# Performance work log

Measured on AMD Instinct MI355X. Metric: run time of the kernel, lower is better.

Reference implementation:

```python
"""Hybrid bidirectional encoder layer with two parallel token mixers on one normalised input.

Branch A: order-2 Hyena bidirectional long convolution. Filters are implicit and two-sided,
applied via FFT with zero padding to 2L, between gates taken from centred width-3 convolved
projections.
Branch B: LongNet-style dilated sliding-window attention. There are three head groups with
(window, dilation) = (128,1), (512,4), (2048,16). Keys are gathered by stride (residue-class
subsequences) into banded blocks. Logits get QK-norm and a shared T5 relative bias. The group
outputs are combined with weights proportional to their softmax denominators.

The branches are projected to D_MODEL, merged by per-channel sigmoid gates and passed through
one output projection with a residual. A squared-ReLU MLP sub-layer follows.

The same weights are applied to two request batches.
Inputs:  x_prompt (BATCH, SEQ, D_MODEL), x_sample (DEC_BATCH, DEC_SEQ, D_MODEL), weights.
Outputs: (y_prompt (BATCH, SEQ, D_MODEL), y_sample (DEC_BATCH, DEC_SEQ, D_MODEL)).
"""
import math, functools
import jax, jax.numpy as jnp
from jax import lax

D_MODEL = 1024
BATCH = 32
SEQ = 2048
DEPTH = 1
DEC_BATCH = 1
DEC_SEQ = 16384

HEAD_DIM = 128
HEADS_PER_GROUP = 4
DILATION_GROUPS = ((128, 1), (512, 4), (2048, 16))
N_GROUPS = len(DILATION_GROUPS)
N_ATTN_HEADS = N_GROUPS * HEADS_PER_GROUP
ATTN_WIDTH = N_ATTN_HEADS * HEAD_DIM
ATTN_OUT_WIDTH = HEADS_PER_GROUP * HEAD_DIM
BAND_BLOCK = 64
N_BUCKETS = 32
MAX_DISTANCE = 1024
HYENA_WIDTH = D_MODEL
HYENA_ORDER = 2
SHORT_CONV = 3
FILTER_BANDS = 16
FILTER_EMB_DIM = 2 * FILTER_BANDS + 1
FILTER_HIDDEN = 64
N_FILTER_CH = HYENA_ORDER * 2 * HYENA_WIDTH
FILTER_OUT_SCALE = 0.02
DECAY_TARGET = 1e-2
FAST_DECAY_PCT = 0.3
SLOW_DECAY_PCT = 1.5
N_BRANCHES = 2
D_FF = 4 * D_MODEL
IN_WIDTH = 3 * ATTN_WIDTH + (HYENA_ORDER + 1) * HYENA_WIDTH + N_BRANCHES * D_MODEL
NORM_EPS = 1e-6
MASK_VALUE = -1e30


def rms_norm(x, g):
    xf = x.astype(jnp.float32)
    y = xf * lax.rsqrt(jnp.mean(xf * xf, axis=-1, keepdims=True) + NORM_EPS)
    return (y * g.astype(jnp.float32)).astype(x.dtype)


def t5_bucket(rel):
    nb = N_BUCKETS // 2
    max_exact = nb // 2
    side = jnp.where(rel > 0, nb, 0)
    n = jnp.abs(rel)
    nf = jnp.maximum(n, 1).astype(jnp.float32)
    large = max_exact + (jnp.log(nf / max_exact) / math.log(MAX_DISTANCE / max_exact)
                         * (nb - max_exact)).astype(jnp.int32)
    large = jnp.minimum(large, nb - 1)
    return side + jnp.where(n < max_exact, n, large)


def dilated_band_attention(q, k, v, bias_table, dil, radius):
    B, L, G, hd = q.shape
    M = L // dil
    nblk = -(-M // BAND_BLOCK)
    Mp = nblk * BAND_BLOCK

    def to_sub(t):
        return t.reshape(B, M, dil, G, hd).transpose(0, 2, 1, 3, 4)

    def windows(t):
        tp = jnp.pad(t, ((0, 0), (0, 0), (BAND_BLOCK, Mp - M + BAND_BLOCK), (0, 0), (0, 0)))
        tp = tp.reshape(B, dil, nblk + 2, BAND_BLOCK, G, hd)
        return jnp.concatenate([tp[:, :, :-2], tp[:, :, 1:-1], tp[:, :, 2:]], axis=3)

    qs = jnp.pad(to_sub(q), ((0, 0), (0, 0), (0, Mp - M), (0, 0), (0, 0)))
    qb = qs.reshape(B, dil, nblk, BAND_BLOCK, G, hd)
    kw = windows(to_sub(k))
    vw = windows(to_sub(v))

    scores = jnp.einsum('bdnqgh,bdnkgh->bdngqk', qb, kw,
                        preferred_element_type=jnp.float32) * (HEAD_DIM ** -0.5)
    qi = jnp.arange(BAND_BLOCK)[:, None]
    kj = jnp.arange(3 * BAND_BLOCK)[None, :]
    delta = kj - BAND_BLOCK - qi
    bias = bias_table[t5_bucket(delta * dil)].astype(jnp.float32)
    bias = bias.transpose(2, 0, 1)
    key_m = jnp.arange(nblk)[:, None, None] * BAND_BLOCK - BAND_BLOCK + kj[None]
    valid = (jnp.abs(delta) <= radius)[None] & (key_m >= 0) & (key_m < M)
    scores = jnp.where(valid[:, None], scores + bias, MASK_VALUE)

    mx = jnp.max(scores, axis=-1, keepdims=True)
    p = jnp.exp(scores - mx)
    den = jnp.sum(p, axis=-1, keepdims=True)
    out = jnp.einsum('bdngqk,bdnkgh->bdnqgh', (p / den).astype(v.dtype), vw)
    lse = (mx + jnp.log(den))[..., 0]

    out = out.reshape(B, dil, Mp, G, hd)[:, :, :M].transpose(0, 2, 1, 3, 4).reshape(B, L, G, hd)
    lse = lse.transpose(0, 1, 2, 4, 3).reshape(B, dil, Mp, G)[:, :, :M]
    lse = lse.transpose(0, 2, 1, 3).reshape(B, L, G)
    return out.astype(jnp.float32), lse


def short_conv3(u, w, b):
    up = jnp.pad(u, ((0, 0), (1, 1), (0, 0)))
    return up[:, :-2] * w[0] + up[:, 1:-1] * w[1] + up[:, 2:] * w[2] + b


def hyena_filters(L, w1, b1, w2, b2, w3, b3, w4, freq):
    f32 = jnp.float32
    t = jnp.linspace(0.0, 1.0, L, dtype=f32)[:, None]
    ang = 2.0 * math.pi * jnp.arange(L, dtype=f32)[:, None] / L
    bands = jnp.linspace(1e-4, FILTER_BANDS - 1, FILTER_BANDS, dtype=f32)[None, :]
    z = jnp.concatenate([t, jnp.cos(bands * ang), -jnp.sin(bands * ang)], axis=-1)
    fr = freq.astype(f32)
    h = jnp.sin(fr * (z @ w1.astype(f32) + b1.astype(f32)))
    h = jnp.sin(fr * (h @ w2.astype(f32) + b2.astype(f32)))
    h = jnp.sin(fr * (h @ w3.astype(f32) + b3.astype(f32)))
    h = (h @ w4.astype(f32)).reshape(L, HYENA_ORDER, 2, HYENA_WIDTH)
    min_decay = math.log(DECAY_TARGET) / SLOW_DECAY_PCT
    max_decay = math.log(DECAY_TARGET) / FAST_DECAY_PCT
    deltas = jnp.linspace(min_decay, max_decay, HYENA_WIDTH, dtype=f32)
    decay = jnp.exp(-t * jnp.abs(deltas)[None, :])
    return h * decay[:, None, None, :]


def bidir_long_conv(z, h_fwd, h_bwd, skip):
    L = z.shape[1]
    k2 = jnp.concatenate([h_fwd, jnp.zeros_like(h_fwd[:1]), h_bwd[:0:-1]], axis=0)
    zf = z.astype(jnp.float32)
    spec = jnp.fft.rfft(zf, n=2 * L, axis=1) * jnp.fft.rfft(k2, axis=0)[None]
    y = jnp.fft.irfft(spec, n=2 * L, axis=1)[:, :L]
    return (y + zf * skip.astype(jnp.float32)).astype(z.dtype)


def encoder_layer(x, rel_bias, g_mix, w_in, g_q, g_k, w_attn_branch, w_short, b_short,
                  filt_w1, filt_b1, filt_w2, filt_b2, filt_w3, filt_b3, filt_w4, filt_freq,
                  filt_skip, w_hyena_branch, w_out, g_mlp, w_ff1, w_ff2):
    B, L, _ = x.shape
    h = rms_norm(x, g_mix)
    proj = h @ w_in
    q, k, v, hy, gate_logits = jnp.split(
        proj, [ATTN_WIDTH, 2 * ATTN_WIDTH, 3 * ATTN_WIDTH,
               3 * ATTN_WIDTH + (HYENA_ORDER + 1) * HYENA_WIDTH], axis=-1)

    q = rms_norm(q.reshape(B, L, N_ATTN_HEADS, HEAD_DIM), g_q)
    k = rms_norm(k.reshape(B, L, N_ATTN_HEADS, HEAD_DIM), g_k)
    v = v.reshape(B, L, N_ATTN_HEADS, HEAD_DIM)
    outs, lses = [], []
    for gi, (window, dil) in enumerate(DILATION_GROUPS):
        hs = slice(gi * HEADS_PER_GROUP, (gi + 1) * HEADS_PER_GROUP)
        o, s = dilated_band_attention(q[:, :, hs], k[:, :, hs], v[:, :, hs],
                                      rel_bias[:, hs], dil, window // (2 * dil))
        outs.append(o)
        lses.append(s)
    wgt = jax.nn.softmax(jnp.stack(lses, axis=2), axis=2)
    attn = jnp.einsum('blngh,blng->blgh', jnp.stack(outs, axis=2), wgt)
    attn_branch = attn.reshape(B, L, ATTN_OUT_WIDTH).astype(x.dtype) @ w_attn_branch

    hy = short_conv3(hy, w_short, b_short)
    z, *hy_gates = jnp.split(hy, HYENA_ORDER + 1, axis=-1)
    filt = hyena_filters(L, filt_w1, filt_b1, filt_w2, filt_b2, filt_w3, filt_b3, filt_w4, filt_freq)
    for n in range(HYENA_ORDER):
        z = hy_gates[n] * bidir_long_conv(z, filt[:, n, 0], filt[:, n, 1], filt_skip[n])
    hyena_branch = z @ w_hyena_branch

    g_attn, g_hyena = jnp.split(gate_logits, N_BRANCHES, axis=-1)
    merged = jax.nn.sigmoid(g_attn) * attn_branch + jax.nn.sigmoid(g_hyena) * hyena_branch
    x = x + merged @ w_out

    hm = rms_norm(x, g_mlp)
    return x + jnp.square(jax.nn.relu(hm @ w_ff1)) @ w_ff2


def setup_inputs(seed: int = 0) -> dict:
    key = jax.random.key(seed)
    ks = jax.random.split(key, 32)

    def nrm(k, shape, scale):
        return jax.random.normal(k, shape, jnp.float32) * scale

    HW = HYENA_WIDTH
    return {
        'x_prompt': nrm(ks[0], (BATCH, SEQ, D_MODEL), 1.0),
        'x_sample': nrm(ks[1], (DEC_BATCH, DEC_SEQ, D_MODEL), 1.0),
        'rel_bias': nrm(ks[2], (N_BUCKETS, N_ATTN_HEADS), 0.1),
        'g_mix': 1.0 + nrm(ks[3], (DEPTH, D_MODEL), 0.1),
        'w_in': nrm(ks[4], (DEPTH, D_MODEL, IN_WIDTH), D_MODEL ** -0.5),
        'g_q': 1.0 + nrm(ks[5], (DEPTH, HEAD_DIM), 0.1),
        'g_k': 1.0 + nrm(ks[6], (DEPTH, HEAD_DIM), 0.1),
        'w_attn_branch': nrm(ks[7], (DEPTH, ATTN_OUT_WIDTH, D_MODEL), ATTN_OUT_WIDTH ** -0.5),
        'w_short': nrm(ks[8], (DEPTH, SHORT_CONV, (HYENA_ORDER + 1) * HW), SHORT_CONV ** -0.5),
        'b_short': nrm(ks[9], (DEPTH, (HYENA_ORDER + 1) * HW), 0.02),
        'filt_w1': nrm(ks[10], (DEPTH, FILTER_EMB_DIM, FILTER_HIDDEN), FILTER_EMB_DIM ** -0.5),
        'filt_b1': nrm(ks[11], (DEPTH, FILTER_HIDDEN), 0.1),
        'filt_w2': nrm(ks[12], (DEPTH, FILTER_HIDDEN, FILTER_HIDDEN), FILTER_HIDDEN ** -0.5),
        'filt_b2': nrm(ks[13], (DEPTH, FILTER_HIDDEN), 0.1),
        'filt_w3': nrm(ks[14], (DEPTH, FILTER_HIDDEN, FILTER_HIDDEN), FILTER_HIDDEN ** -0.5),
        'filt_b3': nrm(ks[15], (DEPTH, FILTER_HIDDEN), 0.1),
        'filt_w4': nrm(ks[16], (DEPTH, FILTER_HIDDEN, N_FILTER_CH), FILTER_OUT_SCALE * FILTER_HIDDEN ** -0.5),
        'filt_freq': 1.0 + nrm(ks[17], (DEPTH, FILTER_HIDDEN), 0.1),
        'filt_skip': 1.0 + nrm(ks[18], (DEPTH, HYENA_ORDER, HW), 0.1),
        'w_hyena_branch': nrm(ks[19], (DEPTH, HW, D_MODEL), HW ** -0.5),
        'w_out': nrm(ks[20], (DEPTH, D_MODEL, D_MODEL), D_MODEL ** -0.5),
        'g_mlp': 1.0 + nrm(ks[21], (DEPTH, D_MODEL), 0.1),
        'w_ff1': nrm(ks[22], (DEPTH, D_MODEL, D_FF), D_MODEL ** -0.5),
        'w_ff2': nrm(ks[23], (DEPTH, D_FF, D_MODEL), D_FF ** -0.5),
    }


def reference(x_prompt, x_sample, rel_bias, g_mix, w_in, g_q, g_k, w_attn_branch, w_short,
              b_short, filt_w1, filt_b1, filt_w2, filt_b2, filt_w3, filt_b3, filt_w4,
              filt_freq, filt_skip, w_hyena_branch, w_out, g_mlp, w_ff1, w_ff2):
    y_prompt = x_prompt
    y_sample = x_sample
    for l in range(DEPTH):
        layer = functools.partial(
            encoder_layer, rel_bias=rel_bias, g_mix=g_mix[l], w_in=w_in[l], g_q=g_q[l],
            g_k=g_k[l], w_attn_branch=w_attn_branch[l], w_short=w_short[l],
            b_short=b_short[l], filt_w1=filt_w1[l], filt_b1=filt_b1[l], filt_w2=filt_w2[l],
            filt_b2=filt_b2[l], filt_w3=filt_w3[l], filt_b3=filt_b3[l], filt_w4=filt_w4[l],
            filt_freq=filt_freq[l], filt_skip=filt_skip[l],
            w_hyena_branch=w_hyena_branch[l], w_out=w_out[l], g_mlp=g_mlp[l],
            w_ff1=w_ff1[l], w_ff2=w_ff2[l])
        y_prompt = layer(y_prompt)
        y_sample = layer(y_sample)
    return (y_prompt, y_sample)
```

## Files before the change

kernel.hip:

```cpp
#include <hip/hip_runtime.h>
#include <hip/hip_cooperative_groups.h>
#include <cstdio>
namespace cg = cooperative_groups;

#define LAS __attribute__((address_space(3)))
#define GAS __attribute__((address_space(1)))
typedef unsigned short u16;
typedef short bf16x8 __attribute__((ext_vector_type(8)));
typedef short s16x4 __attribute__((ext_vector_type(4)));
typedef float f32x4 __attribute__((ext_vector_type(4)));
typedef float f32x16 __attribute__((ext_vector_type(16)));
typedef unsigned u32x4 __attribute__((ext_vector_type(4)));
typedef unsigned u32x2 __attribute__((ext_vector_type(2)));

#ifndef N_LAUNCH_MODE
#define N_LAUNCH_MODE 1
#endif

constexpr int DM = 1024, TALL = 81920, TS = 16384, NSL = 5, INW = 9728, DFF = 4096;
constexpr int NPOS = 2048 + 16384;
constexpr int LDS_BYTES = 147456;

constexpr size_t al256(size_t x) { return (x + 255) & ~(size_t)255; }
constexpr size_t O_WIN = 0;
// ... 464 lines not shown
  const GAS u16* src_base = (const GAS u16*)src_base_;
  const int dch = ht & 15;
  float gv[8];
  if (gk) {
#pragma unroll
    for (int e = 0; e < 8; ++e) gv[e] = gk[dch * 8 + e];
  }
  u32x4 vv[16];
#pragma unroll
  for (int it = 0; it < 16; ++it) {
    const int kl = (ht >> 4) + 16 * it; int m = m0 - 64 + kl; m = m < 0 ? 0 : (m > M - 1 ? M - 1 : m);
    vv[it] = *(const GAS u32x4*)(src_base + (size_t)(b * L + m * dil + r) * 4608 + dch * 8);
  }
#pragma unroll
  for (int it = 0; it < 16; ++it) {
    const int kl = (ht >> 4) + 16 * it, m = m0 - 64 + kl; const bool valid = (m >= 0) && (m < M);
    u32x4 v = vv[it];
    if (!valid) { v.x = 0u; LAUNDER_V(v.x); v.y = v.x; v.z = v.x; v.w = v.x; }
    if (gk) {
      float f[8] = {lo16(v.x), hi16(v.x), lo16(v.y), hi16(v.y), lo16(v.z), hi16(v.z), lo16(v.w), hi16(v.w)};
      float s = 0.f;
#pragma unroll
      for (int e = 0; e < 8; ++e) s += f[e] * f[e];
      s += __shfl_xor(s, 1); s += __shfl_xor(s, 2); s += __shfl_xor(s, 4); s += __shfl_xor(s, 8);
      const float rs = rsqrtf(s * (1.0f / 128.0f) + 1e-6f);
      v.x = pk2(f[0] * rs * gv[0], f[1] * rs * gv[1]); v.y = pk2(f[2] * rs * gv[2], f[3] * rs * gv[3]);
      v.z = pk2(f[4] * rs * gv[4], f[5] * rs * gv[5]); v.w = pk2(f[6] * rs * gv[6], f[7] * rs * gv[7]);
    }
    *(LAS u32x4*)(img + kl * KROW + dch * 16) = v;
  }
}

__device__ __forceinline__ void attn_item(const Params& P, int slice, int item, LAS unsigned char* lds) {
  unsigned char* ws = P.ws; LAUNDER_S(ws); int tid = threadIdx.x; LAUNDER_V(tid);
  const int wave = __builtin_amdgcn_readfirstlane(tid >> 6), lane = tid & 63, half = wave >> 2, wq = wave & 3, ht = tid & 255, qn = lane & 31, h = lane >> 5;
  const int L = slice < 4 ? 2048 : 16384;
  const int hi = item * 2 + half, gi = hi >> 9, rem = hi & 511, g = rem >> 7, ci = rem & 127;
  const int dil = 1 << (2 * gi), M = L / dil, cps = L >> 7, b = ci / cps, cr = ci % cps, cpr = M >> 7, r = cr / cpr, chunk = cr % cpr, m0 = chunk * 128, head = gi * 4 + g;
  const u16* qkv = (const u16*)(ws + O_QKV);
  LAS unsigned char* img = lds + half * KHALF;
  LAS float* bl = (LAS float*)(lds + 2 * KHALF + half * 1024);
  stage_kv(qkv + 1536 + head * 128, b, L, dil, r, m0, M, img, P.in[I_GK], ht);
  if (ht < 129) bl[ht] = ((const float*)(ws + O_BIAS))[head * 129 + ht];
  const int mq = m0 + 32 * wq + qn, tokq = b * L + mq * dil + r;
  bf16x8 Qf[8];
  {
    u32x4 qv[8]; float s = 0.f;
#pragma unroll
    for (int ks = 0; ks < 8; ++ks) { qv[ks] = *(const u32x4*)(qkv + (size_t)tokq * 4608 + head * 128 + 16 * ks + 8 * h);
      const float f0 = lo16(qv[ks].x), f1 = hi16(qv[ks].x), f2 = lo16(qv[ks].y), f3 = hi16(qv[ks].y), f4 = lo16(qv[ks].z), f5 = hi16(qv[ks].z), f6 = lo16(qv[ks].w), f7 = hi16(qv[ks].w);
      s += f0 * f0 + f1 * f1 + f2 * f2 + f3 * f3 + f4 * f4 + f5 * f5 + f6 * f6 + f7 * f7; }
    s += __shfl_xor(s, 32);
    const float rs = rsqrtf(s * (1.0f / 128.0f) + 1e-6f) * 0.08838834764831845f;
    const float* gq = P.in[I_GQ];
#pragma unroll
    for (int ks = 0; ks < 8; ++ks) {
      const f32x4 g0 = *(const f32x4*)(gq + 16 * ks + 8 * h), g1 = *(const f32x4*)(gq + 16 * ks + 8 * h + 4);
      u32x4 o; o.x = pk2(lo16(qv[ks].x) * rs * g0[0], hi16(qv[ks].x) * rs * g0[1]); o.y = pk2(lo16(qv[ks].y) * rs * g0[2], hi16(qv[ks].y) * rs * g0[3]);
      o.z = pk2(lo16(qv[ks].z) * rs * g1[0], hi16(qv[ks].z) * rs * g1[1]); o.w = pk2(lo16(qv[ks].w) * rs * g1[2], hi16(qv[ks].w) * rs * g1[3]);
      Qf[ks] = __builtin_bit_cast(bf16x8, o);
    }
  }
  __syncthreads();
  f32x16 sc[5];
#pragma unroll
  for (int kt = 0; kt < 5; ++kt) {
#pragma unroll
    for (int i = 0; i < 16; ++i) sc[kt][i] = 0.f;
    const LAS unsigned char* kp = img + (32 * wq + 32 * kt + qn) * KROW + 16 * h;
#pragma unroll
    for (int ks = 0; ks < 8; ++ks) { const bf16x8 a = *(const LAS bf16x8*)(kp + 32 * ks); sc[kt] = __builtin_amdgcn_mfma_f32_32x32x16_bf16(a, Qf[ks], sc[kt], 0, 0, 0); }
  }
  float mx = -3.0e38f;
#pragma unroll
  for (int kt = 0; kt < 5; ++kt)
#pragma unroll
    for (int i = 0; i < 16; ++i) {
      const int keyl = 32 * kt + (i & 3) + 8 * (i >> 2) + 4 * h; const int delta = keyl - 64 - qn; const int km = m0 - 64 + 32 * wq + keyl;
      const bool valid = (delta >= -64) && (delta <= 64) && (km >= 0) && (km < M);
      int bi = delta + 64; bi = bi < 0 ? 0 : (bi > 128 ? 128 : bi);
      const float sv = valid ? sc[kt][i] + bl[bi] : -1e30f;
      sc[kt][i] = sv; mx = fmaxf(mx, sv);
    }
  mx = fmaxf(mx, __shfl_xor(mx, 32));
  float den = 0.f;
#pragma unroll
  for (int kt = 0; kt < 5; ++kt)
#pragma unroll
    for (int i = 0; i < 16; ++i) { const float pe = __expf(sc[kt][i] - mx); sc[kt][i] = pe; den += pe; }
  den += __shfl_xor(den, 32);
  const float inv = 1.0f / den;
  if (h == 0) ((float*)(ws + O_LSE))[((size_t)(gi * 4 + g)) * TS + b * L + r * M + mq] = mx + __logf(den);
  __syncthreads();
  stage_kv(qkv + 3072 + head * 128, b, L, dil, r, m0, M, img, nullptr, ht);
  __syncthreads();
  f32x16 oa[4];
#pragma unroll
  for (int dt = 0; dt < 4; ++dt)
#pragma unroll
    for (int i = 0; i < 16; ++i) oa[dt][i] = 0.f;
  const int i16 = lane & 15, q4 = i16 >> 2, p4 = i16 & 3, blk = (lane >> 4) & 1;
#pragma unroll
  for (int kt = 0; kt < 5; ++kt)
#pragma unroll
    for (int s = 0; s < 2; ++s) {
      u32x4 pb; pb.x = pk2(sc[kt][8 * s + 0] * inv, sc[kt][8 * s + 1] * inv); pb.y = pk2(sc[kt][8 * s + 2] * inv, sc[kt][8 * s + 3] * inv);
      pb.z = pk2(sc[kt][8 * s + 4] * inv, sc[kt][8 * s + 5] * inv); pb.w = pk2(sc[kt][8 * s + 6] * inv, sc[kt][8 * s + 7] * inv);
      const bf16x8 bfr = __builtin_bit_cast(bf16x8, pb);
      const LAS unsigned char* vp = img + (32 * wq + 32 * kt + 16 * s + 4 * h + q4) * KROW + 2 * (16 * blk + 4 * p4);
#pragma unroll
      for (int dt = 0; dt < 4; ++dt) {
        const s16x4 lo = __builtin_amdgcn_ds_read_tr16_b64_v4i16((LAS s16x4*)(vp + 64 * dt));
        const s16x4 hi4 = __builtin_amdgcn_ds_read_tr16_b64_v4i16((LAS s16x4*)(vp + 64 * dt + 8 * KROW));
        const bf16x8 a = __builtin_shufflevector(lo, hi4, 0, 1, 2, 3, 4, 5, 6, 7);
        oa[dt] = __builtin_amdgcn_mfma_f32_32x32x16_bf16(a, bfr, oa[dt], 0, 0, 0);
      }
    }
  u16* o3 = (u16*)(ws + O_O3) + ((size_t)gi * TS + tokq) * 512 + g * 128;
#pragma unroll
  for (int dt = 0; dt < 4; ++dt)
#pragma unroll
    for (int g4 = 0; g4 < 4; ++g4) {
      u32x2 o; o.x = pk2(oa[dt][4 * g4], oa[dt][4 * g4 + 1]); o.y = pk2(oa[dt][4 * g4 + 2], oa[dt][4 * g4 + 3]);
      *(u32x2*)(o3 + 32 * dt + 8 * g4 + 4 * h) = o;
    }
  __syncthreads();
}

constexpr int ZBLK = 272;
constexpr int ZS_BYTES = 128 * ZBLK + 512;
constexpr int WIN_COPY = 544, WIN_BYTES = 8 * WIN_COPY;
constexpr int CONV_GRP = 4;
constexpr int CONV_ZERO_OFF = 2 * ZS_BYTES + 2 * 2 * CONV_GRP * WIN_BYTES;

struct Sc4Raw { u32x2 v; unsigned pr, nr; };
__device__ __forceinline__ Sc4Raw sc4_load(const u16* row_, int tok) {
  const GAS u16* row = (const GAS u16*)row_;
  Sc4Raw r; r.v = *(const GAS u32x2*)(row + (unsigned)tok);
  const int ip = tok > 0 ? tok - 1 : 0, in = tok + 4 < TS ? tok + 4 : TS - 1;
  r.pr = (unsigned)row[(unsigned)ip]; r.nr = (unsigned)row[(unsigned)in];
  return r;
}
__device__ __forceinline__ f32x4 sc4_apply(const Sc4Raw& r, int tok, int L, float w0, float w1, float w2, float bb) {
  const float c0 = lo16(r.v.x), c1 = hi16(r.v.x), c2 = lo16(r.v.y), c3 = hi16(r.v.y);
  const float pv = ((tok & (L - 1)) == 0) ? 0.f : bf2f(r.pr);
  const float nx = (((tok + 4) & (L - 1)) == 0) ? 0.f : bf2f(r.nr);
  f32x4 o; o[0] = w0 * pv + w1 * c0 + w2 * c1 + bb; o[1] = w0 * c0 + w1 * c1 + w2 * c2 + bb; o[2] = w0 * c1 + w1 * c2 + w2 * c3 + bb; o[3] = w0 * c2 + w1 * c3 + w2 * nx + bb;
  return o;
}
__device__ __forceinline__ f32x4 sc4(const u16* row_, int tok, int L, float w0, float w1, float w2, float bb) { const Sc4Raw r = sc4_load(row_, tok); return sc4_apply(r, tok, L, w0, w1, w2, bb); }

__device__ __forceinline__ void conv_item(const Params& P, int slice, int item, LAS unsigned char* lds) {
  unsigned char* ws = P.ws; LAUNDER_S(ws); int tid = threadIdx.x; LAUNDER_V(tid);
  const int wave = __builtin_amdgcn_readfirstlane(tid >> 6), lane = tid & 63, chh = wave >> 2, w4 = wave & 3, wm = w4 & 1, wn = (w4 >> 1) ^ chh  , ht = tid & 255, ln = lane & 31, h = lane >> 5;
  const int c = item * 2 + chh;
  const int L = slice < 4 ? 2048 : 16384, nb = slice < 4 ? 8 : 1, nblk = 128 / nb, nbsh = slice < 4 ? 3 : 0;
  const u16* hyT = (const u16*)(ws + O_HYT);
  LAS unsigned char* Zs = lds + chh * ZS_BYTES;
  LAS unsigned char* Wn = lds + 2 * ZS_BYTES + chh * 2 * CONV_GRP * WIN_BYTES;
  const float* wsh = P.in[I_WSH]; const float* bsh = P.in[I_BSH];
  if (tid < 64) *(LAS unsigned*)(lds + CONV_ZERO_OFF + 4 * tid) = 0u;
  {
    const u16* row = hyT + (size_t)c * TS; const float w0 = wsh[c], w1 = wsh[3072 + c], w2 = wsh[6144 + c], bb = bsh[c];
#pragma unroll
    for (int hh = 0; hh < 2; ++hh) {
      Sc4Raw zr[4][2];
#pragma unroll
      for (int i4 = 0; i4 < 4; ++i4) { const int tok = 8 * (ht + 256 * (4 * hh + i4)); zr[i4][0] = sc4_load(row, tok); zr[i4][1] = sc4_load(row, tok + 4); }
      __builtin_amdgcn_sched_barrier(0);
#pragma unroll
      for (int i4 = 0; i4 < 4; ++i4) {
        const int tok = 8 * (ht + 256 * (4 * hh + i4));
        const f32x4 a = sc4_apply(zr[i4][0], tok, L, w0, w1, w2, bb), bq = sc4_apply(zr[i4][1], tok + 4, L, w0, w1, w2, bb);
        const int Bk = tok >> 7, bs = Bk / nblk;
        u32x4 o; o.x = pk2(a[0], a[1]); o.y = pk2(a[2], a[3]); o.z = pk2(bq[0], bq[1]); o.w = pk2(bq[2], bq[3]);
        *(LAS u32x4*)(Zs + Bk * ZBLK + bs * 32 + 2 * (tok & 127)) = o;
      }
      __builtin_amdgcn_sched_barrier(0);
    }
  }
  const int nsteps = 2 * nblk - 1, dmin = -(nblk - 1);
  int aro[2];
#pragma unroll
  for (int mt = 0; mt < 2; ++mt) { const int i = 64 * wm + 32 * mt + ln; aro[mt] = (i & 7) * WIN_COPY + 2 * (128 + 8 * h - (i & ~7)); }
  const int wdo = (ht >> 5) * WIN_COPY + 4 * (ht & 31);

  for (int order = 0; order < 2; ++order) {
    const GAS u16* G = (const GAS u16*)(ws + (L == 2048 ? O_G2K : O_G16K)) + (size_t)(order * 1024 + c) * (size_t)(2 * L);
    f32x16 acc[2][2];
#pragma unroll
    for (int a = 0; a < 2; ++a)
#pragma unroll
      for (int b2 = 0; b2 < 2; ++b2)
#pragma unroll
        for (int i = 0; i < 16; ++i) acc[a][b2][i] = 0.f;
    unsigned wl[8];
    const int ub = L - 129 + 2 * (ht & 31) - (ht >> 5);
#define CONV_LOADWIN(dd) do { _Pragma("unroll") for (int q = 0; q < 4; ++q) { const int u = ub + 64 * q - 128 * (dd); \
      int i0 = u + (u > L - 1 ? 1 : 0), i1 = u + 1 + (u >= L - 1 ? 1 : 0); i0 = i0 < 0 ? 0 : (i0 > 2 * L - 1 ? 2 * L - 1 : i0); i1 = i1 < 0 ? 0 : (i1 > 2 * L - 1 ? 2 * L - 1 : i1); \
      wl[2 * q] = (unsigned)G[(unsigned)i0]; wl[2 * q + 1] = (unsigned)G[(unsigned)i1]; } } while (0)
#define CONV_STOREWIN(t) do { LAS unsigned char* wd_ = Wn + ((((t) >> 2) & 1) * CONV_GRP + ((t) & 3)) * WIN_BYTES + wdo; _Pragma("unroll") for (int q = 0; q < 8; ++q) LAUNDER_V(wl[q]); _Pragma("unroll") for (int q = 0; q < 4; ++q) \
      *(LAS unsigned*)(wd_ + 128 * q) = wl[2 * q] | (wl[2 * q + 1] << 16); } while (0)
#define CONV_ROT() do { } while (0)
    { unsigned w4[CONV_GRP][8];
#pragma unroll
      for (int t0 = 0; t0 < CONV_GRP; ++t0) { CONV_LOADWIN(dmin + t0);
#pragma unroll
        for (int q = 0; q < 8; ++q) w4[t0][q] = wl[q]; }
      __builtin_amdgcn_sched_barrier(0);
#pragma unroll
      for (int t0 = 0; t0 < CONV_GRP; ++t0) {
#pragma unroll
        for (int q = 0; q < 8; ++q) wl[q] = w4[t0][q];
        CONV_STOREWIN(t0); }
    }
    __syncthreads();
    const int q0 = 2 * wn, q1 = 2 * wn + 1;
    const int lo0 = ((32 * q0) >> nbsh) - (nblk - 1), hi0 = (32 * q0 + 31) >> nbsh, lo1 = ((32 * q1) >> nbsh) - (nblk - 1), hi1 = (32 * q1 + 31) >> nbsh;
    const int n0 = 32 * q0 + ln, n1 = 32 * q1 + ln;
    const int bk0 = n0 >> nbsh, bs0 = n0 & (nb - 1); (void)n1;
    const LAS unsigned char* zb0 = Zs + (bs0 * nblk) * ZBLK + bs0 * 32 + 16 * h;
#define bk1 (bk0 + (32 >> nbsh))
#define zb1 zb0
    bf16x8 fa[10], fb[8];
#define CONV_MFMA(a_, b_, c_) __builtin_amdgcn_mfma_f32_32x32x16_bf16((a_), (b_), (c_), 0, 0, 0)
#define CONV_WB(st) (Wn + ((((st) >> 2) & 1) * CONV_GRP + ((st) & 3)) * WIN_BYTES + aro[0])
#define CONV_BP(T, e) ((((bk##T) - (e)) >= 0 && ((bk##T) - (e)) < nblk) ? zb##T + ((bk##T) - (e)) * ZBLK : (const LAS unsigned char*)(lds + CONV_ZERO_OFF))
#define CONV_TILESTEP(TT, NBP, PF, NWB) do { \
      const LAS unsigned char* nbp_ = (NBP); const LAS unsigned char* nwb_ = (NWB); \
      __builtin_amdgcn_sched_barrier(0); __builtin_amdgcn_s_setprio(1); \
      _Pragma("unroll") for (int ks = 0; ks < 8; ++ks) { \
        acc[0][TT] = CONV_MFMA(fa[ks + 2], fb[ks], acc[0][TT]); acc[1][TT] = CONV_MFMA(fa[ks], fb[ks], acc[1][TT]); \
        fb[ks] = *(const LAS bf16x8*)(nbp_ + 32 * ks); \
        if (PF) fa[ks] = *(const LAS bf16x8*)(nwb_ + 32 * (ks - 2)); \
      } \
      if (PF) { fa[8] = *(const LAS bf16x8*)(nwb_ + 32 * 6); fa[9] = *(const LAS bf16x8*)(nwb_ + 32 * 7); } \
      _Pragma("unroll") for (int ks = 0; ks < 8; ++ks) { __builtin_amdgcn_sched_group_barrier(0x008, 2, 0); __builtin_amdgcn_sched_group_barrier(0x100, (PF) ? 2 : 1, 0); } \
      if (PF) __builtin_amdgcn_sched_group_barrier(0x100, 2, 0); \
      __builtin_amdgcn_sched_barrier(0); __builtin_amdgcn_s_setprio(0); \
    } while (0)
#define CONV_HEAD() const int step = d - dmin; if (step + CONV_GRP < nsteps) CONV_LOADWIN(d + CONV_GRP); __builtin_amdgcn_sched_barrier(0)
#define CONV_TAIL() if (step + CONV_GRP < nsteps) CONV_STOREWIN(step + CONV_GRP); if ((step & 1) == 1 || step + 1 == nsteps) __syncthreads()
#define CONV_TAILT() if (step + CONV_GRP < nsteps) CONV_STOREWIN(step + CONV_GRP); \
      if (step + 1 == nsteps) __syncthreads(); \
      else if ((step & 1) == 1) { asm volatile("s_waitcnt lgkmcnt(15)" ::: "memory"); __builtin_amdgcn_s_barrier(); asm volatile("" ::: "memory"); }
    for (int d = dmin; d < lo0; ++d) { CONV_HEAD(); CONV_TAIL(); }
    {
      const LAS unsigned char* wb = CONV_WB(lo0 - dmin); const LAS unsigned char* bp = CONV_BP(0, lo0);
#pragma unroll
      for (int k = 0; k < 10; ++k) fa[k] = *(const LAS bf16x8*)(wb + 32 * (k - 2));
#pragma unroll
      for (int ks = 0; ks < 8; ++ks) fb[ks] = *(const LAS bf16x8*)(bp + 32 * ks);
    }
    for (int d = lo0; d < lo1; ++d) { CONV_HEAD(); CONV_TILESTEP(0, CONV_BP(0, d + 1), 1, CONV_WB(step + 1)); CONV_TAILT(); }
    for (int d = lo1; d <= hi0; ++d) { CONV_HEAD(); CONV_TILESTEP(0, CONV_BP(1, d), 0, Wn);
      CONV_TILESTEP(1, (d + 1 <= hi0) ? CONV_BP(0, d + 1) : CONV_BP(1, d + 1), 1, CONV_WB(step + 1)); CONV_TAILT(); }
    for (int d = hi0 + 1; d <= hi1; ++d) { CONV_HEAD(); CONV_TILESTEP(1, CONV_BP(1, d + 1), 1, CONV_WB(step + 1)); CONV_TAILT(); }
    for (int d = hi1 + 1; d < nblk; ++d) { CONV_HEAD(); CONV_TAIL(); }
#undef bk1
#undef zb1
#undef CONV_MFMA
#undef CONV_WB
#undef CONV_BP
#undef CONV_TILESTEP
#undef CONV_HEAD
#undef CONV_TAIL
#undef CONV_TAILT

#undef CONV_ROT
#undef CONV_LOADWIN
#undef CONV_STOREWIN
    {
      const int gc = 1024 * (order + 1) + c; const u16* grow = hyT + (size_t)gc * TS;
      const float w0 = wsh[gc], w1 = wsh[3072 + gc], w2 = wsh[6144 + gc], bb = bsh[gc], skip = P.in[I_FSK][order * 1024 + c];
      GAS u16* zt = (GAS u16*)(ws + O_ZT) + (size_t)c * TS;
      int te = threadIdx.x; LAUNDER_V(te); const int ln = te & 31, h = (te >> 5) & 1;
#pragma unroll
      for (int nt = 0; nt < 2; ++nt) {
        const int n = 32 * (2 * wn + nt) + ln, bk = n >> nbsh, bs = n & (nb - 1), Bo = bs * nblk + bk;
        Sc4Raw gr[2][4];
#pragma unroll
        for (int mt = 0; mt < 2; ++mt)
#pragma unroll
          for (int g4 = 0; g4 < 4; ++g4) gr[mt][g4] = sc4_load(grow, Bo * 128 + 64 * wm + 32 * mt + 8 * g4 + 4 * h);
        __builtin_amdgcn_sched_barrier(0);
#pragma unroll
        for (int mt = 0; mt < 2; ++mt)
#pragma unroll
          for (int g4 = 0; g4 < 4; ++g4) {
            const int s0 = 64 * wm + 32 * mt + 8 * g4 + 4 * h, tok = Bo * 128 + s0;
            LAS u32x2* zp = (LAS u32x2*)(Zs + Bo * ZBLK + bs * 32 + 2 * s0);
            const u32x2 zv = *zp; const f32x4 gt = sc4_apply(gr[mt][g4], tok, L, w0, w1, w2, bb);
            const float y0 = gt[0] * (acc[mt][nt][4 * g4 + 0] + skip * lo16(zv.x)), y1 = gt[1] * (acc[mt][nt][4 * g4 + 1] + skip * hi16(zv.x));
            const float y2 = gt[2] * (acc[mt][nt][4 * g4 + 2] + skip * lo16(zv.y)), y3 = gt[3] * (acc[mt][nt][4 * g4 + 3] + skip * hi16(zv.y));
            u32x2 o; o.x = pk2(y0, y1); o.y = pk2(y2, y3);
            if (order == 0) *zp = o; else *(GAS u32x2*)(zt + (unsigned)tok) = o;
          }
        __builtin_amdgcn_sched_barrier(0);
      }
    }
    __syncthreads();
  }
}

__device__ __forceinline__ void phase_combine(const Params& P, int slice, LAS unsigned char* lds) {
  unsigned char* ws = P.ws; LAUNDER_S(ws); int tid = threadIdx.x; LAUNDER_V(tid); const int bid = blockIdx.x, G = gridDim.x;
  const GAS float* lse = (const GAS float*)(ws + O_LSE); const GAS u16* o3 = (const GAS u16*)(ws + O_O3); GAS u16* att = (GAS u16*)(ws + O_ATT);
  const int Lc = slice < 4 ? 2048 : 16384;
  for (int idx0 = bid * 512 + tid; idx0 < TS * 64; idx0 += 2 * G * 512) {
    float l[2][3]; u32x4 ov[2][3]; int tokv[2], chv[2]; bool ok[2];
#pragma unroll
    for (int r = 0; r < 2; ++r) {
      int idx = idx0 + r * G * 512; ok[r] = idx < TS * 64; idx = ok[r] ? idx : idx0;
      const int tok = idx >> 6, ch = idx & 63, g = ch >> 4; tokv[r] = tok; chv[r] = ch;
      const int tl = tok & (Lc - 1), tb = tok - tl;
      l[r][0] = lse[(size_t)(0 + g) * TS + tok];
      l[r][1] = lse[(size_t)(4 + g) * TS + tb + (tl & 3) * (Lc >> 2) + (tl >> 2)];
      l[r][2] = lse[(size_t)(8 + g) * TS + tb + (tl & 15) * (Lc >> 4) + (tl >> 4)];
#pragma unroll
      for (int gi = 0; gi < 3; ++gi) ov[r][gi] = *(const GAS u32x4*)(o3 + ((size_t)gi * TS + tok) * 512 + ch * 8);
    }
    __builtin_amdgcn_sched_barrier(0);
#pragma unroll
    for (int r = 0; r < 2; ++r) {
      const float m = fmaxf(l[r][0], fmaxf(l[r][1], l[r][2])); float e0 = __expf(l[r][0] - m), e1 = __expf(l[r][1] - m), e2 = __expf(l[r][2] - m);
      const float inv = __builtin_amdgcn_rcpf(e0 + e1 + e2); e0 *= inv; e1 *= inv; e2 *= inv;
      const u32x4 a = ov[r][0], b = ov[r][1], cc = ov[r][2];
      u32x4 o;
      o.x = pk2(e0 * lo16(a.x) + e1 * lo16(b.x) + e2 * lo16(cc.x), e0 * hi16(a.x) + e1 * hi16(b.x) + e2 * hi16(cc.x));
      o.y = pk2(e0 * lo16(a.y) + e1 * lo16(b.y) + e2 * lo16(cc.y), e0 * hi16(a.y) + e1 * hi16(b.y) + e2 * hi16(cc.y));
      o.z = pk2(e0 * lo16(a.z) + e1 * lo16(b.z) + e2 * lo16(cc.z), e0 * hi16(a.z) + e1 * hi16(b.z) + e2 * hi16(cc.z));
      o.w = pk2(e0 * lo16(a.w) + e1 * lo16(b.w) + e2 * lo16(cc.w), e0 * hi16(a.w) + e1 * hi16(b.w) + e2 * hi16(cc.w));
      if (ok[r]) *(GAS u32x4*)(att + (size_t)tokv[r] * 512 + chv[r] * 8) = o;
    }
    __builtin_amdgcn_sched_barrier(0);
  }
  const GAS u16* zt = (const GAS u16*)(ws + O_ZT); GAS u16* zr = (GAS u16*)(ws + O_ZR); LAS u16* tl = (LAS u16*)lds;
  for (int tile0 = bid; tile0 < 16 * 256; tile0 += 8 * G) {
    u32x4 tv[8];
#pragma unroll
    for (int kk = 0; kk < 8; ++kk) { int tile = tile0 + kk * G; tile = tile < 16 * 256 ? tile : tile0;
      const int cb = tile >> 8, tb = tile & 255; tv[kk] = *(const GAS u32x4*)(zt + (size_t)(cb * 64 + (tid >> 3)) * TS + tb * 64 + 8 * (tid & 7)); }
    __builtin_amdgcn_sched_barrier(0);
#pragma unroll
    for (int kk = 0; kk < 8; ++kk) {
      const int tile = tile0 + kk * G;
      if (tile < 16 * 256) {
        const int cb = tile >> 8, tb = tile & 255, c0 = cb * 64, t0 = tb * 64;
        { const int cc = tid >> 3, k = tid & 7; LAS unsigned* d = (LAS unsigned*)(tl + cc * 72 + 8 * k); d[0] = tv[kk].x; d[1] = tv[kk].y; d[2] = tv[kk].z; d[3] = tv[kk].w; }
        __syncthreads();
        { const int tt = tid >> 3, k = tid & 7; unsigned e[8];
#pragma unroll
          for (int j = 0; j < 8; ++j) e[j] = tl[(8 * k + j) * 72 + tt];
          u32x4 o; o.x = e[0] | (e[1] << 16); o.y = e[2] | (e[3] << 16); o.z = e[4] | (e[5] << 16); o.w = e[6] | (e[7] << 16);
          *(GAS u32x4*)(zr + (size_t)(t0 + tt) * 1024 + c0 + 8 * k) = o; }
        __syncthreads();
      }
    }
  }
}

constexpr int NPHASE = 2 + 3 * NSL + 2 + (NSL + 1);
#ifndef PHM
#define PHM 0xffff
#endif
__global__ void __launch_bounds__(512) fwd_megakernel(Params P) {
  extern __shared__ __attribute__((aligned(16))) unsigned char shm[];
  LAS unsigned char* lds = (LAS unsigned char*)shm;
  cg::grid_group grid = cg::this_grid();
  if (blockIdx.x == 0 && threadIdx.x == 0) __hip_atomic_store((unsigned*)(P.ws + O_CTR), 0u, __ATOMIC_RELAXED, __HIP_MEMORY_SCOPE_AGENT);
  for (int ph = P.ph_lo; ph < P.ph_hi; ++ph) {
    unsigned char* ws = P.ws; LAUNDER_S(ws);
    if (ph == 0) { if (PHM & 1) phase_prep(P, lds); }
    else {
      const int q = ph - 2, s = q / 3, k = q % 3;
      if (ph >= 2 && ph < 2 + 3 * NSL && k == 0) {
        const int NATT = 768, NCONV = 512;
        for (int it = blockIdx.x; it < NATT + NCONV; it += gridDim.x) { if (it < NATT) attn_item(P, s, it, lds); else conv_item(P, s, it - NATT, lds); }
      } else if (ph >= 2 && ph < 2 + 3 * NSL && k == 1) {
        phase_combine(P, s, lds);
      } else {
        const int PH_OUT = 2 + 3 * NSL, c = ph - (PH_OUT + 2);
        int ng;
        if (ph == 1) ng = 2; else if (ph < PH_OUT) ng = (s < NSL - 1) ? 3 : 2; else if (ph == PH_OUT) ng = 1; else if (ph == PH_OUT + 1) ng = 0; else ng = (c == 0 || c == NSL) ? 1 : 2;
        if (ph == PH_OUT + 1) {
          const GAS float* sp = (const GAS float*)(ws + O_SSQ2); GAS float* r2 = (GAS float*)(ws + O_RSTD2);
          int t3 = threadIdx.x; LAUNDER_V(t3);
          for (int row = blockIdx.x * 512 + t3; row < TALL; row += gridDim.x * 512) {
            float pq[16];
#pragma unroll
            for (int q2 = 0; q2 < 16; ++q2) pq[q2] = sp[(size_t)q2 * TALL + row];
            float sst = 0.f;
#pragma unroll
            for (int q2 = 0; q2 < 16; ++q2) sst += pq[q2];
            r2[row] = rsqrtf(sst * (1.0f / 1024.0f) + 1e-6f); }
        }
#pragma nounroll
        for (int gi = 0; gi < ng; ++gi) {
          const u16* A; const u16* Bt; int M = TS, N = 1024, K = 1024, mode, slo = 0, shi = 0, sl = 0;
          if (ph == 1 && gi == 0) { A = (const u16*)(ws + O_H3); Bt = (const u16*)(ws + O_W4); M = NPOS; N = 4096; K = 256; mode = EM_FILT; slo = 0; shi = 1 << 30; }
          else if (ph == 1 || (ph < PH_OUT && gi == 2)) { sl = (ph == 1) ? 0 : s + 1; A = (const u16*)(ws + O_XB) + (size_t)sl * TS * DM; Bt = (const u16*)(ws + O_WIN); N = INW; mode = EM_INPROJ; slo = 18; shi = 30; }
          else if (ph < PH_OUT && gi == 0) { sl = s; A = (const u16*)(ws + O_ATT); Bt = (const u16*)(ws + O_WAB); K = 512; mode = EM_AB; }
          else if (ph < PH_OUT) { sl = s; A = (const u16*)(ws + O_ZR); Bt = (const u16*)(ws + O_WHB); mode = EM_HBR; }
          else if (ph == PH_OUT) { A = (const u16*)(ws + O_MG); Bt = (const u16*)(ws + O_WOUT); M = TALL; mode = EM_OUT; }
          else if ((c > 0 && gi == 0) || c == NSL) { sl = c - 1; A = (const u16*)(ws + O_HB + (size_t)(sl & 1) * HB_BYTES); Bt = (const u16*)(ws + O_WF2); K = DFF; mode = EM_FF2; }
          else { sl = c; A = (const u16*)(ws + O_X2B) + (size_t)sl * TS * DM; Bt = (const u16*)(ws + O_WF1); N = DFF; mode = EM_FF1; }
          run_gemm(P, lds, A, Bt, M, N, K, mode, sl, slo, shi);
        }
      }
    }
    if (ph + 1 < P.ph_hi) {
      asm volatile("s_waitcnt vmcnt(0) lgkmcnt(0)" ::: "memory");
      __syncthreads();
      if (ph == P.ph_lo) {
        if (threadIdx.x < 64) { __builtin_amdgcn_fence(__ATOMIC_RELEASE, "agent"); asm volatile("s_waitcnt vmcnt(0)" ::: "memory"); }
        __syncthreads();
        grid.sync();
        __builtin_amdgcn_fence(__ATOMIC_ACQUIRE, "agent");
        asm volatile("s_waitcnt vmcnt(0)" ::: "memory");
      } else {
        if (threadIdx.x == 0) {
          unsigned* ctr = (unsigned*)(ws + O_CTR);
          const unsigned target = (unsigned)(ph - P.ph_lo) * gridDim.x;
          __builtin_amdgcn_fence(__ATOMIC_RELEASE, "agent");
          asm volatile("s_waitcnt vmcnt(0)" ::: "memory");
          __hip_atomic_fetch_add(ctr, 1u, __ATOMIC_RELAXED, __HIP_MEMORY_SCOPE_AGENT);
          while (__hip_atomic_load(ctr, __ATOMIC_RELAXED, __HIP_MEMORY_SCOPE_AGENT) < target) __builtin_amdgcn_s_sleep(2);
          __builtin_amdgcn_fence(__ATOMIC_ACQUIRE, "agent");
          asm volatile("s_waitcnt vmcnt(0)" ::: "memory");
        }
        __syncthreads();
      }
    }
  }
}

extern "C" void kernel_launch(void* const* d_in, const int* in_sizes, int n_in, void* d_out, int out_size, void* d_ws, size_t ws_size, hipStream_t stream) {
  static int grid_blocks = 0;
  if (!grid_blocks) {
    if (n_in != 24 || ws_size < WS_END) { fprintf(stderr, "kernel_launch: unexpected n_in %d or ws_size %zu (< %zu)\n", n_in, ws_size, (size_t)WS_END); grid_blocks = -1; return; }
    int dev = 0, cus = 0, per_cu = 0;
    hipGetDevice(&dev);
    hipDeviceGetAttribute(&cus, hipDeviceAttributeMultiprocessorCount, dev);
    if (hipFuncSetAttribute((const void*)fwd_megakernel, hipFuncAttributeMaxDynamicSharedMemorySize, LDS_BYTES) != hipSuccess) { fprintf(stderr, "hipFuncSetAttribute failed\n"); grid_blocks = -1; return; }
    hipOccupancyMaxActiveBlocksPerMultiprocessor(&per_cu, (const void*)fwd_megakernel, 512, LDS_BYTES);
    if (per_cu < 1) per_cu = 1;
    grid_blocks = cus * per_cu;
  }
  if (grid_blocks < 0) return;
  Params p{};
// ... 15 lines not shown
```

Baseline: 7.278 ms.

## Switch long-conv Toeplitz matmul from 32x32x16 to 16x16x32 MFMA tiles

Rewrites the Hyena long-convolution inner loop to use 16x16x32 bf16 MFMA instead of 32x32x16. The accumulator layout becomes a 4x4 grid of f32x4 tiles, and the A-window offsets, B fragment addressing and epilogue indexing are remapped to match. The partial-wait barrier variant (CONV_TAILT) is dropped in favour of full __syncthreads. The goal is better interleaving of LDS loads with smaller MFMAs and possibly lower register pressure. The cost is more MFMA issues and more LDS fragment loads, plus stronger synchronisation.

```diff
diff --git a/kernel.hip b/kernel.hip
--- a/kernel.hip
+++ b/kernel.hip
@@ -640,7 +640,7 @@
 
 __device__ __forceinline__ void conv_item(const Params& P, int slice, int item, LAS unsigned char* lds) {
   unsigned char* ws = P.ws; LAUNDER_S(ws); int tid = threadIdx.x; LAUNDER_V(tid);
-  const int wave = __builtin_amdgcn_readfirstlane(tid >> 6), lane = tid & 63, chh = wave >> 2, w4 = wave & 3, wm = w4 & 1, wn = (w4 >> 1) ^ chh  , ht = tid & 255, ln = lane & 31, h = lane >> 5;
+  const int wave = __builtin_amdgcn_readfirstlane(tid >> 6), lane = tid & 63, chh = wave >> 2, w4 = wave & 3, wm = w4 & 1, wn = (w4 >> 1) ^ chh  , ht = tid & 255, l16 = lane & 15, kc = lane >> 4;
   const int c = item * 2 + chh;
   const int L = slice < 4 ? 2048 : 16384, nb = slice < 4 ? 8 : 1, nblk = 128 / nb, nbsh = slice < 4 ? 3 : 0;
   const u16* hyT = (const u16*)(ws + O_HYT);
@@ -668,20 +668,16 @@
     }
   }
   const int nsteps = 2 * nblk - 1, dmin = -(nblk - 1);
-  int aro[2];
-#pragma unroll
-  for (int mt = 0; mt < 2; ++mt) { const int i = 64 * wm + 32 * mt + ln; aro[mt] = (i & 7) * WIN_COPY + 2 * (128 + 8 * h - (i & ~7)); }
+  const int aroA = (l16 & 7) * WIN_COPY + 2 * (128 + 8 * kc - 64 * wm - (l16 & 8));
   const int wdo = (ht >> 5) * WIN_COPY + 4 * (ht & 31);
 
   for (int order = 0; order < 2; ++order) {
     const GAS u16* G = (const GAS u16*)(ws + (L == 2048 ? O_G2K : O_G16K)) + (size_t)(order * 1024 + c) * (size_t)(2 * L);
-    f32x16 acc[2][2];
-#pragma unroll
-    for (int a = 0; a < 2; ++a)
-#pragma unroll
-      for (int b2 = 0; b2 < 2; ++b2)
-#pragma unroll
-        for (int i = 0; i < 16; ++i) acc[a][b2][i] = 0.f;
+    f32x4 acc[4][4];
+#pragma unroll
+    for (int a = 0; a < 4; ++a)
+#pragma unroll
+      for (int b2 = 0; b2 < 4; ++b2) acc[a][b2] = (f32x4){0.f, 0.f, 0.f, 0.f};
     unsigned wl[8];
     const int ub = L - 129 + 2 * (ht & 31) - (ht >> 5);
 #define CONV_LOADWIN(dd) do { _Pragma("unroll") for (int q = 0; q < 4; ++q) { const int u = ub + 64 * q - 128 * (dd); \
@@ -705,55 +701,54 @@
     __syncthreads();
     const int q0 = 2 * wn, q1 = 2 * wn + 1;
     const int lo0 = ((32 * q0) >> nbsh) - (nblk - 1), hi0 = (32 * q0 + 31) >> nbsh, lo1 = ((32 * q1) >> nbsh) - (nblk - 1), hi1 = (32 * q1 + 31) >> nbsh;
-    const int n0 = 32 * q0 + ln, n1 = 32 * q1 + ln;
+    const int n0 = 32 * q0 + l16, n1 = 32 * q1 + l16;
     const int bk0 = n0 >> nbsh, bs0 = n0 & (nb - 1); (void)n1;
-    const LAS unsigned char* zb0 = Zs + (bs0 * nblk) * ZBLK + bs0 * 32 + 16 * h;
+    const LAS unsigned char* zb0 = Zs + (bs0 * nblk) * ZBLK + bs0 * 32 + 16 * kc;
 #define bk1 (bk0 + (32 >> nbsh))
 #define zb1 zb0
     bf16x8 fa[10], fb[8];
-#define CONV_MFMA(a_, b_, c_) __builtin_amdgcn_mfma_f32_32x32x16_bf16((a_), (b_), (c_), 0, 0, 0)
-#define CONV_WB(st) (Wn + ((((st) >> 2) & 1) * CONV_GRP + ((st) & 3)) * WIN_BYTES + aro[0])
-#define CONV_BP(T, e) ((((bk##T) - (e)) >= 0 && ((bk##T) - (e)) < nblk) ? zb##T + ((bk##T) - (e)) * ZBLK : (const LAS unsigned char*)(lds + CONV_ZERO_OFF))
-#define CONV_TILESTEP(TT, NBP, PF, NWB) do { \
-      const LAS unsigned char* nbp_ = (NBP); const LAS unsigned char* nwb_ = (NWB); \
+#define CONV_MFMA(a_, b_, c_) __builtin_amdgcn_mfma_f32_16x16x32_bf16((a_), (b_), (c_), 0, 0, 0)
+#define CONV_WB(st) (Wn + ((((st) >> 2) & 1) * CONV_GRP + ((st) & 3)) * WIN_BYTES + aroA)
+#define CONV_BPH(T, H, e) ((((bk##T) + (H) * (16 >> nbsh) - (e)) >= 0 && ((bk##T) + (H) * (16 >> nbsh) - (e)) < nblk) ? zb##T + ((bk##T) + (H) * (16 >> nbsh) - (e)) * ZBLK : (const LAS unsigned char*)(lds + CONV_ZERO_OFF))
+#define CONV_TILESTEP(TT, NBP0, NBP1, PF, NWB) do { \
+      const LAS unsigned char* nb0_ = (NBP0); const LAS unsigned char* nb1_ = (NBP1); const LAS unsigned char* nwb_ = (NWB); \
       __builtin_amdgcn_sched_barrier(0); __builtin_amdgcn_s_setprio(1); \
-      _Pragma("unroll") for (int ks = 0; ks < 8; ++ks) { \
-        acc[0][TT] = CONV_MFMA(fa[ks + 2], fb[ks], acc[0][TT]); acc[1][TT] = CONV_MFMA(fa[ks], fb[ks], acc[1][TT]); \
-        fb[ks] = *(const LAS bf16x8*)(nbp_ + 32 * ks); \
-        if (PF) fa[ks] = *(const LAS bf16x8*)(nwb_ + 32 * (ks - 2)); \
+      _Pragma("unroll") for (int ks = 0; ks < 4; ++ks) { \
+        _Pragma("unroll") for (int hh = 0; hh < 2; ++hh) { \
+          _Pragma("unroll") for (int mt = 0; mt < 4; ++mt) acc[mt][2 * TT + hh] = CONV_MFMA(fa[2 * ks - mt + 3], fb[4 * hh + ks], acc[mt][2 * TT + hh]); \
+          fb[4 * hh + ks] = *(const LAS bf16x8*)((hh ? nb1_ : nb0_) + 64 * ks); \
+        } \
+        if (PF) { fa[2 * ks] = *(const LAS bf16x8*)(nwb_ + 32 * (2 * ks - 3)); fa[2 * ks + 1] = *(const LAS bf16x8*)(nwb_ + 32 * (2 * ks - 2)); } \
       } \
-      if (PF) { fa[8] = *(const LAS bf16x8*)(nwb_ + 32 * 6); fa[9] = *(const LAS bf16x8*)(nwb_ + 32 * 7); } \
-      _Pragma("unroll") for (int ks = 0; ks < 8; ++ks) { __builtin_amdgcn_sched_group_barrier(0x008, 2, 0); __builtin_amdgcn_sched_group_barrier(0x100, (PF) ? 2 : 1, 0); } \
+      if (PF) { fa[8] = *(const LAS bf16x8*)(nwb_ + 32 * 5); fa[9] = *(const LAS bf16x8*)(nwb_ + 32 * 6); } \
+      _Pragma("unroll") for (int ks = 0; ks < 4; ++ks) { __builtin_amdgcn_sched_group_barrier(0x008, 4, 0); __builtin_amdgcn_sched_group_barrier(0x100, 1, 0); \
+        __builtin_amdgcn_sched_group_barrier(0x008, 4, 0); __builtin_amdgcn_sched_group_barrier(0x100, (PF) ? 3 : 1, 0); } \
       if (PF) __builtin_amdgcn_sched_group_barrier(0x100, 2, 0); \
       __builtin_amdgcn_sched_barrier(0); __builtin_amdgcn_s_setprio(0); \
     } while (0)
 #define CONV_HEAD() const int step = d - dmin; if (step + CONV_GRP < nsteps) CONV_LOADWIN(d + CONV_GRP); __builtin_amdgcn_sched_barrier(0)
 #define CONV_TAIL() if (step + CONV_GRP < nsteps) CONV_STOREWIN(step + CONV_GRP); if ((step & 1) == 1 || step + 1 == nsteps) __syncthreads()
-#define CONV_TAILT() if (step + CONV_GRP < nsteps) CONV_STOREWIN(step + CONV_GRP); \
-      if (step + 1 == nsteps) __syncthreads(); \
-      else if ((step & 1) == 1) { asm volatile("s_waitcnt lgkmcnt(15)" ::: "memory"); __builtin_amdgcn_s_barrier(); asm volatile("" ::: "memory"); }
     for (int d = dmin; d < lo0; ++d) { CONV_HEAD(); CONV_TAIL(); }
     {
-      const LAS unsigned char* wb = CONV_WB(lo0 - dmin); const LAS unsigned char* bp = CONV_BP(0, lo0);
-#pragma unroll
-      for (int k = 0; k < 10; ++k) fa[k] = *(const LAS bf16x8*)(wb + 32 * (k - 2));
-#pragma unroll
-      for (int ks = 0; ks < 8; ++ks) fb[ks] = *(const LAS bf16x8*)(bp + 32 * ks);
-    }
-    for (int d = lo0; d < lo1; ++d) { CONV_HEAD(); CONV_TILESTEP(0, CONV_BP(0, d + 1), 1, CONV_WB(step + 1)); CONV_TAILT(); }
-    for (int d = lo1; d <= hi0; ++d) { CONV_HEAD(); CONV_TILESTEP(0, CONV_BP(1, d), 0, Wn);
-      CONV_TILESTEP(1, (d + 1 <= hi0) ? CONV_BP(0, d + 1) : CONV_BP(1, d + 1), 1, CONV_WB(step + 1)); CONV_TAILT(); }
-    for (int d = hi0 + 1; d <= hi1; ++d) { CONV_HEAD(); CONV_TILESTEP(1, CONV_BP(1, d + 1), 1, CONV_WB(step + 1)); CONV_TAILT(); }
+      const LAS unsigned char* wb = CONV_WB(lo0 - dmin); const LAS unsigned char* bp0 = CONV_BPH(0, 0, lo0); const LAS unsigned char* bp1 = CONV_BPH(0, 1, lo0);
+#pragma unroll
+      for (int k = 0; k < 10; ++k) fa[k] = *(const LAS bf16x8*)(wb + 32 * (k - 3));
+#pragma unroll
+      for (int ks = 0; ks < 4; ++ks) { fb[ks] = *(const LAS bf16x8*)(bp0 + 64 * ks); fb[4 + ks] = *(const LAS bf16x8*)(bp1 + 64 * ks); }
+    }
+    for (int d = lo0; d < lo1; ++d) { CONV_HEAD(); CONV_TILESTEP(0, CONV_BPH(0, 0, d + 1), CONV_BPH(0, 1, d + 1), 1, CONV_WB(step + 1)); CONV_TAIL(); }
+    for (int d = lo1; d <= hi0; ++d) { CONV_HEAD(); CONV_TILESTEP(0, CONV_BPH(1, 0, d), CONV_BPH(1, 1, d), 0, Wn);
+      CONV_TILESTEP(1, (d + 1 <= hi0) ? CONV_BPH(0, 0, d + 1) : CONV_BPH(1, 0, d + 1), (d + 1 <= hi0) ? CONV_BPH(0, 1, d + 1) : CONV_BPH(1, 1, d + 1), 1, CONV_WB(step + 1)); CONV_TAIL(); }
+    for (int d = hi0 + 1; d <= hi1; ++d) { CONV_HEAD(); CONV_TILESTEP(1, CONV_BPH(1, 0, d + 1), CONV_BPH(1, 1, d + 1), 1, CONV_WB(step + 1)); CONV_TAIL(); }
     for (int d = hi1 + 1; d < nblk; ++d) { CONV_HEAD(); CONV_TAIL(); }
 #undef bk1
 #undef zb1
 #undef CONV_MFMA
 #undef CONV_WB
-#undef CONV_BP
+#undef CONV_BPH
 #undef CONV_TILESTEP
 #undef CONV_HEAD
 #undef CONV_TAIL
-#undef CONV_TAILT
 
 #undef CONV_ROT
 #undef CONV_LOADWIN
@@ -762,28 +757,32 @@
       const int gc = 1024 * (order + 1) + c; const u16* grow = hyT + (size_t)gc * TS;
       const float w0 = wsh[gc], w1 = wsh[3072 + gc], w2 = wsh[6144 + gc], bb = bsh[gc], skip = P.in[I_FSK][order * 1024 + c];
       GAS u16* zt = (GAS u16*)(ws + O_ZT) + (size_t)c * TS;
-      int te = threadIdx.x; LAUNDER_V(te); const int ln = te & 31, h = (te >> 5) & 1;
+      int te = threadIdx.x; LAUNDER_V(te); const int l16 = te & 15, kc = (te >> 4) & 3;
 #pragma unroll
       for (int nt = 0; nt < 2; ++nt) {
-        const int n = 32 * (2 * wn + nt) + ln, bk = n >> nbsh, bs = n & (nb - 1), Bo = bs * nblk + bk;
         Sc4Raw gr[2][4];
 #pragma unroll
-        for (int mt = 0; mt < 2; ++mt)
-#pragma unroll
-          for (int g4 = 0; g4 < 4; ++g4) gr[mt][g4] = sc4_load(grow, Bo * 128 + 64 * wm + 32 * mt + 8 * g4 + 4 * h);
+        for (int hh = 0; hh < 2; ++hh) {
+          const int n = 32 * (2 * wn + nt) + 16 * hh + l16, bk = n >> nbsh, bs = n & (nb - 1), Bo = bs * nblk + bk;
+#pragma unroll
+          for (int mt = 0; mt < 4; ++mt) gr[hh][mt] = sc4_load(grow, Bo * 128 + 64 * wm + 16 * mt + 4 * kc);
+        }
         __builtin_amdgcn_sched_barrier(0);
 #pragma unroll
-        for (int mt = 0; mt < 2; ++mt)
-#pragma unroll
-          for (int g4 = 0; g4 < 4; ++g4) {
-            const int s0 = 64 * wm + 32 * mt + 8 * g4 + 4 * h, tok = Bo * 128 + s0;
+        for (int hh = 0; hh < 2; ++hh) {
+          const int n = 32 * (2 * wn + nt) + 16 * hh + l16, bk = n >> nbsh, bs = n & (nb - 1), Bo = bs * nblk + bk;
+#pragma unroll
+          for (int mt = 0; mt < 4; ++mt) {
+            const int s0 = 64 * wm + 16 * mt + 4 * kc, tok = Bo * 128 + s0;
             LAS u32x2* zp = (LAS u32x2*)(Zs + Bo * ZBLK + bs * 32 + 2 * s0);
-            const u32x2 zv = *zp; const f32x4 gt = sc4_apply(gr[mt][g4], tok, L, w0, w1, w2, bb);
-            const float y0 = gt[0] * (acc[mt][nt][4 * g4 + 0] + skip * lo16(zv.x)), y1 = gt[1] * (acc[mt][nt][4 * g4 + 1] + skip * hi16(zv.x));
-            const float y2 = gt[2] * (acc[mt][nt][4 * g4 + 2] + skip * lo16(zv.y)), y3 = gt[3] * (acc[mt][nt][4 * g4 + 3] + skip * hi16(zv.y));
+            const u32x2 zv = *zp; const f32x4 gt = sc4_apply(gr[hh][mt], tok, L, w0, w1, w2, bb);
+            const f32x4 av = acc[mt][2 * nt + hh];
+            const float y0 = gt[0] * (av[0] + skip * lo16(zv.x)), y1 = gt[1] * (av[1] + skip * hi16(zv.x));
+            const float y2 = gt[2] * (av[2] + skip * lo16(zv.y)), y3 = gt[3] * (av[3] + skip * hi16(zv.y));
             u32x2 o; o.x = pk2(y0, y1); o.y = pk2(y2, y3);
             if (order == 0) *zp = o; else *(GAS u32x2*)(zt + (unsigned)tok) = o;
           }
+        }
         __builtin_amdgcn_sched_barrier(0);
       }
     }
```

New measurement: 7.060 ms. -3.0%, faster.
